# Optimization experiments

Hardware: AMD Instinct MI355X
Metric: run time of the kernel (lower is better)

Reference implementation:

```python
"""Hybrid post-norm decoder layer stack (DeepNorm residual scaling).

Each layer is ONE mixer sub-layer with three parallel branches fed by the same
residual-stream input x (already LayerNorm-ed by the previous layer's post-norm):
  A) mLSTM matrix memory (xLSTM), chunkwise-parallel with running-max stabiliser
  B) short gated depthwise width-3 causal convolution (LFM2 / Hymba style)
  C) 4-head cross-attention into 256 fixed memory tokens
One combined input projection supplies every branch's q/k/v/gates, a SiLU gate
path per branch and three per-channel sigmoid merge gates. Each branch is
projected to D_MODEL, the branches are merged by their sigmoid gates and summed,
then one output projection; x <- LayerNorm(alpha * x + sublayer(x)).

Inputs:  x (BATCH, SEQ, D_MODEL), mem (BATCH, MEM_LEN, D_MODEL), per-layer params
         stacked on a leading DEPTH axis.
Output:  (BATCH, SEQ, D_MODEL)
"""
import jax, jax.numpy as jnp
from jax import lax
import numpy as np

D_MODEL = 4096
BATCH = 4
SEQ = 2048
DEPTH = 1

MEM_LEN = 256
M_HEADS = 8
M_QK_DIM = 256
M_V_DIM = 512
M_QK = M_HEADS * M_QK_DIM
M_V = M_HEADS * M_V_DIM
CHUNK = 64
F_BIAS_LO = 3.0
F_BIAS_HI = 6.0
CONV_WIDTH = 2048
CONV_K = 3
X_HEADS = 4
X_HEAD_DIM = 512
X_W = X_HEADS * X_HEAD_DIM
N_BRANCH = 3
SPLIT_SIZES = (M_QK, M_QK, M_V, M_V, M_V, M_HEADS, M_HEADS,
               CONV_WIDTH, CONV_WIDTH, CONV_WIDTH, CONV_WIDTH,
               X_W, X_W, N_BRANCH * D_MODEL)
VALUE_SLOTS = (2, 9)
F_SLOT = 6
D_IN = sum(SPLIT_SIZES)
DEEPNORM_ALPHA = (2 * DEPTH) ** 0.25
DEEPNORM_BETA = (8 * DEPTH) ** -0.25
LN_EPS = 1e-5


def _layernorm(x, w, b):
    xf = x.astype(jnp.float32)
    mu = xf.mean(-1, keepdims=True)
    var = jnp.mean(jnp.square(xf - mu), -1, keepdims=True)
    return ((xf - mu) * lax.rsqrt(var + LN_EPS)).astype(x.dtype) * w + b


def _mlstm_chunk(carry, inp):
    c_st, n_st, m_st = carry
    q, k, v, ig, lf = inp
    L = q.shape[2]
    b = jnp.cumsum(lf, axis=-1)
    g = b[..., -1]
    causal = jnp.tril(jnp.ones((L, L), dtype=bool))
    log_d = jnp.where(causal, b[..., :, None] - b[..., None, :] + ig[..., None, :], -jnp.inf)
    m_inter = b + m_st[..., None]
    m_t = jnp.maximum(log_d.max(-1), m_inter)
    s = jnp.einsum('bhtk,bhjk->bhtj', q, k) * jnp.exp(log_d - m_t[..., None])
    inter = jnp.exp(m_inter - m_t)
    num = jnp.einsum('bhtj,bhjv->bhtv', s, v) + inter[..., None] * jnp.einsum('bhtk,bhkv->bhtv', q, c_st)
    den = s.sum(-1) + inter * jnp.einsum('bhtk,bhk->bht', q, n_st)
    h = num / jnp.maximum(jnp.abs(den), jnp.exp(-m_t))[..., None]
    w = g[..., None] - b + ig
    m_new = jnp.maximum(g + m_st, w.max(-1))
    decay = jnp.exp(g + m_st - m_new)
    wk = jnp.exp(w - m_new[..., None])[..., None] * k
    c_new = decay[..., None, None] * c_st + jnp.einsum('bhjk,bhjv->bhkv', wk, v)
    n_new = decay[..., None] * n_st + wk.sum(2)
    return (c_new, n_new, m_new), h


def _mlstm(q, k, v, i_pre, f_pre):
    Bsz, S, H, dk = q.shape
    dv = v.shape[-1]
    nc = S // CHUNK
    f32 = jnp.float32

    def to_chunks(t):
        t = t.astype(f32).reshape((Bsz, nc, CHUNK, H) + t.shape[3:])
        return jnp.moveaxis(jnp.moveaxis(t, 1, 0), 3, 2)

    qc = to_chunks(q) * (dk ** -0.5)
    kc, vc = to_chunks(k), to_chunks(v)
    ic = to_chunks(i_pre)
    fc = jax.nn.log_sigmoid(to_chunks(f_pre))
    init = (jnp.zeros((Bsz, H, dk, dv), f32), jnp.zeros((Bsz, H, dk), f32), jnp.zeros((Bsz, H), f32))
    _, hs = lax.scan(_mlstm_chunk, init, (qc, kc, vc, ic, fc))
    hs = jnp.moveaxis(jnp.moveaxis(hs, 0, 1), 3, 2)
    return hs.reshape(Bsz, S, H, dv)


def _layer(x, mem, w_in, b_in, conv_w, mh_norm_w, w_mem_kv, w_proj_m, w_proj_c, w_proj_x, w_out, ln_w, ln_b):
    Bsz, S, _ = x.shape
    u = x @ w_in + b_in
    idx = [int(t) for t in np.cumsum(SPLIT_SIZES)[:-1]]
    mq, mk, mv, mo, mz, mi, mf, cb, cc, cx, cz, xq, xz, gates = jnp.split(u, idx, axis=-1)

    hm = _mlstm(mq.reshape(Bsz, S, M_HEADS, M_QK_DIM), mk.reshape(Bsz, S, M_HEADS, M_QK_DIM),
                mv.reshape(Bsz, S, M_HEADS, M_V_DIM), mi, mf)
    mu = hm.mean(-1, keepdims=True)
    var = jnp.mean(jnp.square(hm - mu), -1, keepdims=True)
    hm = (hm - mu) * lax.rsqrt(var + LN_EPS)
    hm = hm.reshape(Bsz, S, M_V).astype(x.dtype) * mh_norm_w
    y_m = hm * jax.nn.sigmoid(mo) * jax.nn.silu(mz)

    conv_out = lax.conv_general_dilated(cc * cx, conv_w[:, None, :], window_strides=(1,),
                                        padding=[(CONV_K - 1, 0)],
                                        dimension_numbers=('NWC', 'WIO', 'NWC'),
                                        feature_group_count=CONV_WIDTH)
    y_c = cb * conv_out * jax.nn.silu(cz)

    kv = mem @ w_mem_kv
    k_mem, v_mem = jnp.split(kv, 2, axis=-1)
    q = xq.reshape(Bsz, S, X_HEADS, X_HEAD_DIM)
    k_mem = k_mem.reshape(Bsz, -1, X_HEADS, X_HEAD_DIM)
    v_mem = v_mem.reshape(Bsz, -1, X_HEADS, X_HEAD_DIM)
    scores = jnp.einsum('bshd,bmhd->bhsm', q, k_mem).astype(jnp.float32) * (X_HEAD_DIM ** -0.5)
    p = jax.nn.softmax(scores, axis=-1).astype(x.dtype)
    attn = jnp.einsum('bhsm,bmhd->bshd', p, v_mem).reshape(Bsz, S, X_W)
    y_x = attn * jax.nn.silu(xz)

    g_m, g_c, g_x = jnp.split(jax.nn.sigmoid(gates), N_BRANCH, axis=-1)
    merged = g_m * (y_m @ w_proj_m) + g_c * (y_c @ w_proj_c) + g_x * (y_x @ w_proj_x)
    out = merged @ w_out
    return _layernorm(DEEPNORM_ALPHA * x + out, ln_w, ln_b)


def setup_inputs(seed: int = 0) -> dict:
    key = jax.random.key(seed)
    ks = jax.random.split(key, 14)
    nrm = jax.random.normal
    beta = DEEPNORM_BETA
    col_scale = jnp.concatenate([jnp.full((s,), beta if i in VALUE_SLOTS else 1.0, jnp.float32)
                                 for i, s in enumerate(SPLIT_SIZES)])
    w_in = nrm(ks[0], (DEPTH, D_MODEL, D_IN), jnp.float32) * (D_MODEL ** -0.5) * col_scale
    f_off = sum(SPLIT_SIZES[:F_SLOT])
    b_in = 0.01 * nrm(ks[1], (DEPTH, D_IN), jnp.float32)
    b_in = b_in.at[:, f_off:f_off + M_HEADS].add(jnp.linspace(F_BIAS_LO, F_BIAS_HI, M_HEADS))
    conv_w = nrm(ks[2], (DEPTH, CONV_K, CONV_WIDTH), jnp.float32) * (CONV_K ** -0.5)
    mh_norm_w = 1.0 + 0.02 * nrm(ks[3], (DEPTH, M_V), jnp.float32)
    kv_scale = jnp.concatenate([jnp.ones((X_W,), jnp.float32), jnp.full((X_W,), beta, jnp.float32)])
    w_mem_kv = nrm(ks[4], (DEPTH, D_MODEL, 2 * X_W), jnp.float32) * (D_MODEL ** -0.5) * kv_scale
    w_proj_m = nrm(ks[5], (DEPTH, M_V, D_MODEL), jnp.float32) * (M_V ** -0.5) * beta
    w_proj_c = nrm(ks[6], (DEPTH, CONV_WIDTH, D_MODEL), jnp.float32) * (CONV_WIDTH ** -0.5) * beta
    w_proj_x = nrm(ks[7], (DEPTH, X_W, D_MODEL), jnp.float32) * (X_W ** -0.5) * beta
    w_out = nrm(ks[8], (DEPTH, D_MODEL, D_MODEL), jnp.float32) * (D_MODEL ** -0.5) * beta
    ln_w = 1.0 + 0.02 * nrm(ks[9], (DEPTH, D_MODEL), jnp.float32)
    ln_b = 0.02 * nrm(ks[10], (DEPTH, D_MODEL), jnp.float32)
    x = nrm(ks[11], (BATCH, SEQ, D_MODEL), jnp.float32)
    mem = nrm(ks[12], (BATCH, MEM_LEN, D_MODEL), jnp.float32)
    return {"x": x, "mem": mem, "w_in": w_in, "b_in": b_in, "conv_w": conv_w,
            "mh_norm_w": mh_norm_w, "w_mem_kv": w_mem_kv, "w_proj_m": w_proj_m,
            "w_proj_c": w_proj_c, "w_proj_x": w_proj_x, "w_out": w_out,
            "ln_w": ln_w, "ln_b": ln_b}


def reference(x, mem, w_in, b_in, conv_w, mh_norm_w, w_mem_kv, w_proj_m, w_proj_c, w_proj_x, w_out, ln_w, ln_b):
    for l in range(DEPTH):
        x = _layer(x, mem, w_in[l], b_in[l], conv_w[l], mh_norm_w[l], w_mem_kv[l],
                   w_proj_m[l], w_proj_c[l], w_proj_x[l], w_out[l], ln_w[l], ln_b[l])
    return x
```

## Files before the change

### kernel.hip

```cpp
#include <hip/hip_runtime.h>
#include <cstdio>
#include <cstdint>

#define LAS __attribute__((address_space(3)))
#define GAS __attribute__((address_space(1)))
typedef unsigned short bf16_t;
typedef short bf16x8 __attribute__((ext_vector_type(8)));
typedef float f32x4 __attribute__((ext_vector_type(4)));
typedef float f32x2 __attribute__((ext_vector_type(2)));
typedef unsigned u32x4 __attribute__((ext_vector_type(4)));
typedef unsigned u32x2 __attribute__((ext_vector_type(2)));

constexpr int NB = 4, SEQ = 2048, T = NB * SEQ, D = 4096;
constexpr int DIN = 40976, NU = 41216;
constexpr int MEMLEN = 256, TM = NB * MEMLEN;
constexpr int UQ = 0, UK = 2048, UV = 4096, UO = 8192, UZ = 12288, UCB = 16384, UCC = 18432, UCX = 20480, UCZ = 22528,
              UXQ = 24576, UXZ = 26624, UG = 28672, UI = 40960, UF = 40968;
constexpr float LN_EPS = 1e-5f;
constexpr float DN_ALPHA = 1.189207115002721f;

constexpr size_t MiB = 1u << 20;
constexpr size_t WS_CTL = 0, CTL_ZERO_BYTES = 1 * MiB;
constexpr size_t WS_BU = 1 * MiB;
constexpr size_t WS_XB = 2 * MiB;
constexpr size_t WS_MEMB = 66 * MiB;
constexpr size_t WS_WINT = 74 * MiB;
constexpr size_t WS_WKVT = 396 * MiB;
constexpr size_t WS_WPMT = 428 * MiB;
constexpr size_t WS_WPCXT = 460 * MiB;
constexpr size_t WS_WOT = 492 * MiB;
constexpr size_t WS_U = 524 * MiB;
constexpr size_t WS_KMEM = 1168 * MiB;
constexpr size_t WS_VT = 1172 * MiB;
constexpr size_t WS_SC = 1176 * MiB;
constexpr size_t WS_PB = 1208 * MiB;
constexpr size_t WS_HRAW = 1224 * MiB;
constexpr size_t WS_YM = 1288 * MiB;
constexpr size_t WS_YCX = 1352 * MiB;
constexpr size_t WS_MERGED = 1416 * MiB;
constexpr size_t WS_END = 1480 * MiB;
constexpr int CW_BAR = 4096;

constexpr int RING_BYTES = 131072;
constexpr int LDSCTL_OFF = RING_BYTES, MISC_OFF = LDSCTL_OFF + 320;
constexpr int EPI_OFF = RING_BYTES + 1024, EPI_WAVE_BYTES = 16 * 144;
constexpr int LDS_BYTES = 163840;
static_assert(EPI_OFF + 8 * EPI_WAVE_BYTES <= LDS_BYTES, "LDS map");
constexpr int NWAVES = 8;

__device__ __forceinline__ unsigned cvt_pk_bf16(float lo, float hi) { unsigned r; asm("v_cvt_pk_bf16_f32 %0, %1, %2" : "=v"(r) : "v"(lo), "v"(hi)); return r; }
__device__ __forceinline__ float bf_lo(unsigned w) { return __uint_as_float(w << 16); }
__device__ __forceinline__ float bf_hi(unsigned w) { return __uint_as_float(w & 0xffff0000u); }
__device__ __forceinline__ float bf2f(bf16_t h) { return __uint_as_float(((unsigned)h) << 16); }
__device__ __forceinline__ float sigmoidf_(float x) { return __builtin_amdgcn_rcpf(1.0f + __expf(-x)); }
__device__ __forceinline__ float wave_sum(float v) {
#pragma unroll
    for (int o = 1; o < 64; o <<= 1) v += __shfl_xor(v, o);
    return v;
}
__device__ __forceinline__ float wave_max(float v) {
#pragma unroll
    for (int o = 1; o < 64; o <<= 1) v = fmaxf(v, __shfl_xor(v, o));
    return v;
}
#define LDS_WAIT() asm volatile("s_waitcnt lgkmcnt(0)" ::: "memory")
#define VM_WAIT() asm volatile("s_waitcnt vmcnt(0)" ::: "memory")

namespace pg8 {
constexpr int BM = 256, BK = 64, HALF = 128, HTB = HALF * BK * 2, STAGE_BYTES = 8 * HTB;
__host__ __device__ __forceinline__ int lds_byte(int r, int c) { const int st = (r >> 4) * 2 + (c >> 5), rr = r & 15, cc = c & 31, ob = rr * 64 + cc * 2; return st * 1024 + (ob ^ (((ob >> 9) & 1) << 5)); }
__host__ __device__ __forceinline__ void stage_rc(int b, int& R, int& C) { const int st = b / 1024, sb = b % 1024, swz = sb ^ (((sb >> 9) & 1) << 5); R = (st >> 1) * 16 + swz / 64; C = (st & 1) * 32 + (swz % 64) / 2; }
__host__ __device__ __forceinline__ int perm32(int rho) { const int n = rho >> 4, i = rho & 15; return 8 * (i >> 2) + 4 * n + (i & 3); }

struct Unit { const char* A; const char* B; int nt, pm, pn, kind; };

__device__ __forceinline__ bool tile_map(long L, int nM, int nN, int& pm, int& pn) {
    const int nwg = nM * nN; if (L >= nwg) return false;
    int wgid = (int)L; { const int q = nwg / 8, r = nwg % 8, xcd = wgid % 8, off = wgid / 8; wgid = (xcd < r ? xcd * (q + 1) : r * (q + 1) + (xcd - r) * q) + off; }
    const int nig = 8 * nN, gid = wgid / nig, fm = gid * 8, gsz = (nM - fm) < 8 ? (nM - fm) : 8;
    pm = fm + ((wgid % nig) % gsz); pn = (wgid % nig) / gsz; return true;
}

template <class Epi, class Sched, bool ALIGN_EPI, bool SP2, bool APACK, bool BPACK>
// ... 161 lines not shown
        __builtin_amdgcn_s_waitcnt(0);
        unsigned nloc = b.st[0], nx = b.st[1];
        if (nloc == 0u) { xcd_barrier_complete(bar, b.x, nloc, nx); b.st[0] = nloc; b.st[1] = nx; }
        const unsigned old = xb_add(&bar[XB_XSUB(b.x)], 1u);
        const unsigned gen = old / nloc;
        if (old + 1u == (gen + 1u) * nloc) {
            __builtin_amdgcn_fence(__ATOMIC_RELEASE, "agent");
            asm volatile("s_waitcnt vmcnt(0)" ::: "memory");
            const unsigned og = xb_add(&bar[XB_TOP], 1u);
            const unsigned tg = og / nx;
            if (og + 1u == (tg + 1u) * nx) xb_add(&bar[XB_TOPGEN], 1u);
            else XB_SPIN(xb_ld(&bar[XB_TOPGEN]) == tg, bar);
            __builtin_amdgcn_fence(__ATOMIC_ACQUIRE, "agent");
            xb_add(&bar[XB_XGEN(b.x)], 1u);
            asm volatile("s_waitcnt vmcnt(0)" ::: "memory");
        } else {
            XB_SPIN(xb_ld(&bar[XB_XGEN(b.x)]) == gen, bar);
            __builtin_amdgcn_fence(__ATOMIC_ACQUIRE, "agent");
            asm volatile("s_waitcnt vmcnt(0)" ::: "memory");
        }
    }
    __syncthreads();
}

struct Params {
    const float *x, *mem, *w_in, *b_in, *conv_w, *mh_norm_w, *w_mem_kv, *w_proj_m, *w_proj_c, *w_proj_x, *w_out, *ln_w, *ln_b;
    float* out; unsigned char* ws;
    int ph_lo, ph_hi;
};

__device__ __forceinline__ void transpose_item_pk(const float* src, size_t src_ld, int col0, int ncv, unsigned char* img, int ktiles, int n0, int k0, LAS unsigned* scr, int lane, int kdst_off = 0) {
    const float* sp = src + (size_t)k0 * src_ld + col0 + lane;
    if (ncv > 0) {
#pragma unroll 8
        for (int i = 0; i < 32; ++i) {
            float a = 0.f, b = 0.f;
            if (lane < ncv) { a = sp[(size_t)(2 * i) * src_ld]; b = sp[(size_t)(2 * i + 1) * src_ld]; }
            scr[i * 66 + lane] = cvt_pk_bf16(a, b);
        }
    } else {
#pragma unroll 8
        for (int i = 0; i < 32; ++i) scr[i * 66 + lane] = 0u;
    }
    LDS_WAIT(); asm volatile("" ::: "memory");
    const int rr = lane >> 2, ch = lane & 3;
    unsigned char* blk = img + ((size_t)(2 * (n0 >> 8)) * ktiles + ((k0 + kdst_off) >> 6)) * PKB;
    const int wcs = (n0 >> 6) & 3;
#pragma unroll
    for (int sub = 0; sub < 8; ++sub) {
        const int grp = sub >> 2, np = (sub >> 1) & 1, k32 = sub & 1;
        const int nl = 32 * grp + 8 * (rr >> 2) + 4 * np + (rr & 3);
        const LAS unsigned* s = scr + (16 * k32 + 4 * ch) * 66 + nl;
        u32x4 o; o.x = s[0]; o.y = s[66]; o.z = s[132]; o.w = s[198];
        const int rho = 32 * wcs + 16 * np + rr;
        *(u32x4*)(blk + (size_t)grp * ktiles * PKB + pg8::lds_byte(rho, 32 * k32 + 8 * ch)) = o;
    }
    LDS_WAIT(); asm volatile("" ::: "memory");
}
__device__ __forceinline__ void cvt_item_pk(const float* src, unsigned char* img, int item, int lane) {
    const int rg = item >> 7, cg = item & 127, rr = lane >> 2, ch = lane & 3, row = rg * 16 + rr, col = cg * 32 + 8 * ch;
    const f32x4 a = *(const f32x4*)(src + (size_t)row * 4096 + col), b = *(const f32x4*)(src + (size_t)row * 4096 + col + 4);
    u32x4 o; o.x = cvt_pk_bf16(a[0], a[1]); o.y = cvt_pk_bf16(a[2], a[3]); o.z = cvt_pk_bf16(b[0], b[1]); o.w = cvt_pk_bf16(b[2], b[3]);
    *(u32x4*)(img + pk_off(row, col, 64)) = o;
}
__device__ __forceinline__ void p0_prologue(const Params& p, LAS unsigned char* lds, int gw, int NGW, int wave, int lane) {
    LAS unsigned* scr = (LAS unsigned*)(lds + wave * 8448);
    unsigned char* ws = p.ws;
    constexpr int I_IN = 64 * 644, I_KV = 64 * 64, I_PM = 64 * 64, I_PC = 32 * 64, I_PX = 32 * 64, I_O = 64 * 64;
    constexpr int NITEMS = I_IN + I_KV + I_PM + I_PC + I_PX + I_O;
    for (int it = gw; it < NITEMS; it += NGW) {
        int r = it;
        if (r < I_IN) { const int kb = r / 644, nb = r % 644, n0 = nb * 64; int col0, ncv;
            if (n0 < 16384) { col0 = n0; ncv = 64; } else if (n0 < 40960) { col0 = n0 + 16; ncv = 64; } else if (n0 == 40960) { col0 = 16384; ncv = 16; } else { col0 = 0; ncv = 0; }
            transpose_item_pk(p.w_in, DIN, col0, ncv, ws + WS_WINT, 64, n0, kb * 64, scr, lane); continue; }
        r -= I_IN;
        if (r < I_KV) { transpose_item_pk(p.w_mem_kv, 4096, (r % 64) * 64, 64, ws + WS_WKVT, 64, (r % 64) * 64, (r / 64) * 64, scr, lane); continue; }
        r -= I_KV;
        if (r < I_PM) { transpose_item_pk(p.w_proj_m, 4096, (r % 64) * 64, 64, ws + WS_WPMT, 64, (r % 64) * 64, (r / 64) * 64, scr, lane); continue; }
        r -= I_PM;
        if (r < I_PC) { transpose_item_pk(p.w_proj_c, 4096, (r % 64) * 64, 64, ws + WS_WPCXT, 64, (r % 64) * 64, (r / 64) * 64, scr, lane); continue; }
        r -= I_PC;
        if (r < I_PX) { transpose_item_pk(p.w_proj_x, 4096, (r % 64) * 64, 64, ws + WS_WPCXT, 64, (r % 64) * 64, (r / 64) * 64, scr, lane, 2048); continue; }
        r -= I_PX;
        transpose_item_pk(p.w_out, 4096, (r % 64) * 64, 64, ws + WS_WOT, 64, (r % 64) * 64, (r / 64) * 64, scr, lane);
    }
    for (int it = gw; it < (T / 16) * 128; it += NGW) cvt_item_pk(p.x, ws + WS_XB, it, lane);
    for (int it = gw; it < (TM / 16) * 128; it += NGW) cvt_item_pk(p.mem, ws + WS_MEMB, it, lane);
    float* BU = (float*)(ws + WS_BU);
    for (int c = gw * 64 + lane; c < NU; c += NGW * 64) {
        float v = 0.f;
        if (c < 16384) v = p.b_in[c]; else if (c < 40960) v = p.b_in[c + 16]; else if (c < 40976) v = p.b_in[16384 + (c - 40960)];
        BU[c] = v;
    }
}

__device__ __forceinline__ int act_of(int c0) {
    if (c0 >= UO && c0 < UZ) return 1;
    if (c0 >= UZ && c0 < UCB) return 2;
    if (c0 >= UCZ && c0 < UXQ) return 2;
    if (c0 >= UXZ && c0 < UG) return 2;
    if (c0 >= UG && c0 < UI) return 1;
    return 0;
}
struct SchedP1 {
    int G, c; const char *xb, *memb, *wint, *wkvt;
    __device__ __forceinline__ bool next(int i, Unit& u) const {
        long L = (long)i * G + c;
        if (L < 5152) { pg8::tile_map(L, 32, 161, u.pm, u.pn); u.A = xb + (size_t)u.pm * (128 * PKB); u.B = wint + (size_t)u.pn * (128 * PKB); u.nt = 64; u.kind = 0; return true; }
        L -= 5152;
        if (L < 64) { u.pm = (int)L / 16; u.pn = (int)L % 16; u.A = memb + (size_t)u.pm * (128 * PKB); u.B = wkvt + (size_t)u.pn * (128 * PKB); u.nt = 64; u.kind = 1; return true; }
        return false;
    }
};
struct EpiP1 {
    static constexpr bool PERM = true, KEEP = false;
    bf16_t* U; const float* bU; bf16_t* KMEM; bf16_t* VT; LAS unsigned char* lds;
    __device__ __forceinline__ void operator()(f32x4 (&acc)[2][2][4][2], const Unit& u, int wr, int wc, int fr, int fq) const {
        asm volatile("" : "+v"(fr), "+v"(fq));
#if defined(MK_PROBE_EPI_OFF)
        if (u.kind != 77) return;
// ... 281 lines not shown
#pragma unroll
        for (int j = 0; j < 4; ++j) {
            const unsigned kw[4] = {kk[j].x, kk[j].y, kk[j].z, kk[j].w}, qw[4] = {qq[j].x, qq[j].y, qq[j].z, qq[j].w};
#pragma unroll
            for (int e = 0; e < 4; ++e) {
                const int d = 8 * j + 2 * e;
                const float k0 = iw * bf_lo(kw[e]), k1 = iw * bf_hi(kw[e]), q0 = bf_lo(qw[e]), q1 = bf_hi(qw[e]);
                C[d] = fd * C[d] + k0 * vv; n[d] = fd * n[d] + k0; num += q0 * C[d]; den += q0 * n[d];
                C[d + 1] = fd * C[d + 1] + k1 * vv; n[d + 1] = fd * n[d + 1] + k1; num += q1 * C[d + 1]; den += q1 * n[d + 1];
            }
        }
        const int buf = t & 1;
        part[(buf * 8 + wave) * 64 + lane] = num; if (lane == 0) pden[buf * 8 + wave] = den;
        __syncthreads();
        if (wave == (t & 7)) {
            float nt_ = 0.f, dt_ = 0.f;
#pragma unroll
            for (int w = 0; w < 8; ++w) { nt_ += part[(buf * 8 + w) * 64 + lane]; dt_ += pden[buf * 8 + w]; }
            const float hv = nt_ / fmaxf(fabsf(dt_), __expf(-m));
            HR[(size_t)t * 4096] = (bf16_t)(cvt_pk_bf16(hv, 0.f) & 0xffffu);
        }
    }
    __syncthreads();
}

constexpr int ML_RS = 528, ML_VS = 160;
constexpr int ML_Q = 0, ML_K = 64 * ML_RS, ML_V = 2 * 64 * ML_RS, ML_VSC = ML_V + 64 * ML_VS, ML_CT = ML_VSC + 64 * ML_VS, ML_END = ML_CT + 80 * ML_RS;
static_assert(ML_END <= RING_BYTES, "mLSTM LDS map");
typedef short s16x4 __attribute__((ext_vector_type(4)));
__device__ __forceinline__ bf16x8 tr_pair(const LAS unsigned char* a0, const LAS unsigned char* a1) {
    const s16x4 lo = __builtin_amdgcn_ds_read_tr16_b64_v4i16((LAS s16x4*)a0), hi = __builtin_amdgcn_ds_read_tr16_b64_v4i16((LAS s16x4*)a1);
    return (bf16x8){lo[0], lo[1], lo[2], lo[3], hi[0], hi[1], hi[2], hi[3]};
}
__device__ __forceinline__ void mlstm_unit(const Params& p, LAS unsigned char* lds, int unit, int wave, int lane, int tid) {
    const int s = unit & 7, h = (unit >> 3) & 7, b = unit >> 6;
    const int g = lane >> 4, li = lane & 15, q4 = li >> 2, p4 = lane & 3;
    const int tt = wave >> 1, vh = wave & 1;
    const bf16_t* U = (const bf16_t*)(p.ws + WS_U) + (size_t)(b * SEQ) * NU;
    bf16_t* HR = (bf16_t*)(p.ws + WS_HRAW) + (size_t)(b * SEQ) * 4096 + h * 512 + s * 64;
    const int srow = tid >> 5, sch = tid & 31, vrow = tid >> 3, vch = tid & 7;
    for (int i = tid; i < (80 * ML_RS) / 16; i += NWAVES * 64) *(LAS u32x4*)(lds + ML_CT + 16 * i) = (u32x4){0u, 0u, 0u, 0u};
    if (tid < 64) {
        *(LAS u32x4*)(lds + ML_V + tid * ML_VS + 128) = (u32x4){0x3F80u, 0u, 0u, 0u}; *(LAS u32x4*)(lds + ML_V + tid * ML_VS + 144) = (u32x4){0u, 0u, 0u, 0u};
        *(LAS u32x4*)(lds + ML_VSC + tid * ML_VS + 128) = (u32x4){0u, 0u, 0u, 0u}; *(LAS u32x4*)(lds + ML_VSC + tid * ML_VS + 144) = (u32x4){0u, 0u, 0u, 0u};
    }
    f32x4 cacc[2][5];
#pragma unroll
    for (int a = 0; a < 2; ++a)
#pragma unroll
        for (int v = 0; v < 5; ++v) cacc[a][v] = (f32x4){0.f, 0.f, 0.f, 0.f};
    float m_st = 0.f;
    u32x4 rq[4], rk[4], rv; float ig_n, fp_n;
#define ML_PREFETCH(c) do { const bf16_t* base_ = U + (size_t)((c) * 64) * NU; \
        _Pragma("unroll") for (int i_ = 0; i_ < 4; ++i_) { rq[i_] = *(const u32x4*)(base_ + (size_t)(srow + 16 * i_) * NU + UQ + h * 256 + sch * 8); \
                                                          rk[i_] = *(const u32x4*)(base_ + (size_t)(srow + 16 * i_) * NU + UK + h * 256 + sch * 8); } \
        rv = *(const u32x4*)(base_ + (size_t)vrow * NU + UV + h * 512 + s * 64 + vch * 8); \
        ig_n = bf2f(base_[(size_t)lane * NU + UI + h]); fp_n = bf2f(base_[(size_t)lane * NU + UF + h]); } while (0)
    ML_PREFETCH(0);
    for (int c = 0; c < SEQ / 64; ++c) {
        const float ig = ig_n, fp = fp_n;
        const float lf = fminf(fp, 0.f) - log1pf(__expf(-fabsf(fp)));
        float bs = lf;
#pragma unroll
        for (int o = 1; o < 64; o <<= 1) { const float t_ = __shfl_up(bs, o); if (lane >= o) bs += t_; }
        const float Cj = ig - bs; float cm = Cj;
#pragma unroll
        for (int o = 1; o < 64; o <<= 1) { const float t_ = __shfl_up(cm, o); if (lane >= o) cm = fmaxf(cm, t_); }
        const float Mt = fmaxf(cm, m_st);
        const float gsum = __shfl(bs, 63), M63 = __shfl(Mt, 63);
        const float scale = __expf(Cj - M63), inter = __expf(m_st - Mt), emt = __expf(-(bs + Mt)), decay = __expf(m_st - M63);
        if (c > 0) {
#pragma unroll
            for (int a = 0; a < 2; ++a)
#pragma unroll
                for (int v = 0; v < 5; ++v) { u32x2 w; w.x = cvt_pk_bf16(cacc[a][v][0], cacc[a][v][1]); w.y = cvt_pk_bf16(cacc[a][v][2], cacc[a][v][3]);
                    *(LAS u32x2*)(lds + ML_CT + (16 * v + li) * ML_RS + (16 * (2 * wave + a) + 4 * g) * 2) = w; }
        }
#pragma unroll
        for (int i = 0; i < 4; ++i) { *(LAS u32x4*)(lds + ML_Q + (srow + 16 * i) * ML_RS + sch * 16) = rq[i]; *(LAS u32x4*)(lds + ML_K + (srow + 16 * i) * ML_RS + sch * 16) = rk[i]; }
        *(LAS u32x4*)(lds + ML_V + vrow * ML_VS + vch * 16) = rv;
        { const float sc = __shfl(scale, vrow); u32x4 o;
          o.x = cvt_pk_bf16(bf_lo(rv.x) * sc, bf_hi(rv.x) * sc); o.y = cvt_pk_bf16(bf_lo(rv.y) * sc, bf_hi(rv.y) * sc);
          o.z = cvt_pk_bf16(bf_lo(rv.z) * sc, bf_hi(rv.z) * sc); o.w = cvt_pk_bf16(bf_lo(rv.w) * sc, bf_hi(rv.w) * sc);
          *(LAS u32x4*)(lds + ML_VSC + vrow * ML_VS + vch * 16) = o; }
        if (tid < 64) *(LAS bf16_t*)(lds + ML_VSC + tid * ML_VS + 128) = (bf16_t)(cvt_pk_bf16(scale, 0.f) & 0xffffu);
        __syncthreads();
        if (c + 1 < SEQ / 64) ML_PREFETCH(c + 1);
        const int tcol = 16 * tt + li;
        const float Mt_t = __shfl(Mt, tcol), inter_t = __shfl(inter, tcol), emt_t = __shfl(emt, tcol);
        bf16x8 Bq[8]; f32x4 sacc[4];
#pragma unroll
        for (int j = 0; j < 4; ++j) sacc[j] = (f32x4){0.f, 0.f, 0.f, 0.f};
#pragma unroll
        for (int ks = 0; ks < 8; ++ks) {
            Bq[ks] = *(const LAS bf16x8*)(lds + ML_Q + tcol * ML_RS + g * 16 + ks * 64);
#pragma unroll
            for (int jt = 0; jt < 4; ++jt) if (jt <= tt) {
                const bf16x8 Ak = *(const LAS bf16x8*)(lds + ML_K + (16 * jt + li) * ML_RS + g * 16 + ks * 64);
                sacc[jt] = __builtin_amdgcn_mfma_f32_16x16x32_bf16(Ak, Bq[ks], sacc[jt], 0, 0, 0); }
        }
        bf16x8 sp[2];
#pragma unroll
        for (int ks2 = 0; ks2 < 2; ++ks2) {
            float sv[8];
#pragma unroll
            for (int e = 0; e < 8; ++e) { const int jt = 2 * ks2 + (e >> 2), j = 16 * jt + 4 * g + (e & 3);
                const float cj = __shfl(Cj, j);
                sv[e] = (j <= tcol) ? sacc[jt][e & 3] * __expf(cj - Mt_t) : 0.f; }
            const unsigned w0 = cvt_pk_bf16(sv[0], sv[1]), w1 = cvt_pk_bf16(sv[2], sv[3]), w2 = cvt_pk_bf16(sv[4], sv[5]), w3 = cvt_pk_bf16(sv[6], sv[7]);
            sp[ks2] = (bf16x8){(short)(w0 & 0xffff), (short)(w0 >> 16), (short)(w1 & 0xffff), (short)(w1 >> 16), (short)(w2 & 0xffff), (short)(w2 >> 16), (short)(w3 & 0xffff), (short)(w3 >> 16)};
        }
        f32x4 pacc[3];
#pragma unroll
        for (int a = 0; a < 3; ++a) pacc[a] = (f32x4){0.f, 0.f, 0.f, 0.f};
#pragma unroll
        for (int ks = 0; ks < 8; ++ks)
#pragma unroll
            for (int a = 0; a < 3; ++a) { const int vt = (a == 2) ? 4 : 2 * vh + a;
                const bf16x8 Ac = *(const LAS bf16x8*)(lds + ML_CT + (16 * vt + li) * ML_RS + g * 16 + ks * 64);
                pacc[a] = __builtin_amdgcn_mfma_f32_16x16x32_bf16(Ac, Bq[ks], pacc[a], 0, 0, 0); }
#pragma unroll
        for (int a = 0; a < 3; ++a) pacc[a] = pacc[a] * inter_t;
#pragma unroll
        for (int ks2 = 0; ks2 < 2; ++ks2)
#pragma unroll
            for (int a = 0; a < 3; ++a) { const int vt = (a == 2) ? 4 : 2 * vh + a;
                const LAS unsigned char* ad = lds + ML_V + (32 * ks2 + 4 * g + q4) * ML_VS + (16 * vt + 4 * p4) * 2;
                const bf16x8 Av = tr_pair(ad, ad + 16 * ML_VS);
                pacc[a] = __builtin_amdgcn_mfma_f32_16x16x32_bf16(Av, sp[ks2], pacc[a], 0, 0, 0); }
        { const float den = __shfl(pacc[2][0], li);
          const float inv = 1.0f / fmaxf(fabsf(den), emt_t);
          bf16_t* hp = HR + (size_t)(c * 64 + tcol) * 4096 + 4 * g;
#pragma unroll
          for (int a = 0; a < 2; ++a) { u32x2 w; w.x = cvt_pk_bf16(pacc[a][0] * inv, pacc[a][1] * inv); w.y = cvt_pk_bf16(pacc[a][2] * inv, pacc[a][3] * inv);
              *(u32x2*)(hp + 16 * (2 * vh + a)) = w; } }
#pragma unroll
        for (int a = 0; a < 2; ++a)
#pragma unroll
            for (int v = 0; v < 5; ++v) cacc[a][v] = cacc[a][v] * decay;
#pragma unroll
        for (int ks2 = 0; ks2 < 2; ++ks2) {
            bf16x8 Ak[2];
#pragma unroll
            for (int a = 0; a < 2; ++a) { const LAS unsigned char* ad = lds + ML_K + (32 * ks2 + 8 * g + q4) * ML_RS + (16 * (2 * wave + a) + 4 * p4) * 2; Ak[a] = tr_pair(ad, ad + 4 * ML_RS); }
#pragma unroll
            for (int v = 0; v < 5; ++v) { const LAS unsigned char* ad = lds + ML_VSC + (32 * ks2 + 8 * g + q4) * ML_VS + (16 * v + 4 * p4) * 2;
                const bf16x8 Bv = tr_pair(ad, ad + 4 * ML_VS);
#pragma unroll
                for (int a = 0; a < 2; ++a) cacc[a][v] = __builtin_amdgcn_mfma_f32_16x16x32_bf16(Ak[a], Bv, cacc[a][v], 0, 0, 0); }
        }
        m_st = gsum + M63;
        __syncthreads();
    }
#undef ML_PREFETCH
}

__global__ void __launch_bounds__(NWAVES * 64, 2) mk_fwd(Params p) {
    extern __shared__ __attribute__((aligned(16))) unsigned char lds_raw[];
    LAS unsigned char* lds = (LAS unsigned char*)lds_raw;
    volatile LAS unsigned* MISC = (volatile LAS unsigned*)(lds + MISC_OFF);
    const int tid = threadIdx.x, lane = tid & 63, wave = __builtin_amdgcn_readfirstlane(tid >> 6);
    const int G = gridDim.x, bx = blockIdx.x;
    const int vcu = (G % 8 == 0) ? (bx % 8) * (G / 8) + bx / 8 : bx;
    const int gw = vcu * NWAVES + wave, NGW = G * NWAVES;
    unsigned char* ws = p.ws;
    unsigned* ctl = (unsigned*)(ws + WS_CTL);
    for (int u = tid; u < 1024 / 4; u += NWAVES * 64) ((LAS unsigned*)(lds + LDSCTL_OFF))[u] = 0u;
    __syncthreads();
    const bool one_launch = (p.ph_lo == 0 && p.ph_hi >= 8);
    XcdBarrier bar; bar.bar = ctl + CW_BAR; bar.x = 0; bar.st = nullptr;
    if (one_launch) bar = xcd_barrier_post(ctl + CW_BAR, MISC + 8);
    const int lo = p.ph_lo, hi = p.ph_hi;
#define IN(k) (lo <= (k) && (k) < hi)
#ifndef MK_DUP
#define MK_DUP -1
#endif
#define REP(k) for (int rep_ = 0; rep_ < ((MK_DUP) == (k) ? 2 : 1); ++rep_)
#define GRID_BAR() do { if (one_launch) xcd_barrier(bar); } while (0)

    if (IN(0)) { REP(0) p0_prologue(p, lds, gw, NGW, wave, lane); GRID_BAR(); }
    if (IN(1)) {
        SchedP1 S{G, bx, (const char*)(ws + WS_XB), (const char*)(ws + WS_MEMB), (const char*)(ws + WS_WINT), (const char*)(ws + WS_WKVT)};
        EpiP1 E{(bf16_t*)(ws + WS_U), (const float*)(ws + WS_BU), (bf16_t*)(ws + WS_KMEM), (bf16_t*)(ws + WS_VT), lds};
        REP(1) pg8::gemm_phase<EpiP1, SchedP1, true, true, true, true>(lds, 64 * 16384, 64 * 16384, S, E);
        GRID_BAR();
    }
    if (IN(2)) {
        { SchedQK S{G, bx, (const char*)(ws + WS_U), (const char*)(ws + WS_KMEM)}; EpiSC E{(float*)(ws + WS_SC)};
          REP(2) pg8::gemm_phase<EpiSC, SchedQK, true, true, false, false>(lds, NU * 2, 4096, S, E); }
        REP(8) conv_phase(p, vcu * (NWAVES * 64) + tid, G * NWAVES * 64);
        __syncthreads();
        #if defined(MK_NAIVE_MLSTM)
        for (int unit = bx; unit < 256; unit += G) mlstm_naive(p, lds, unit, wave, lane);
#else
        REP(9) for (int unit = bx; unit < 256; unit += G) mlstm_unit(p, lds, unit, wave, lane, tid);
#endif
        GRID_BAR();
    }
    if (IN(3)) { REP(3) softmax_phase(p, gw, NGW, lane); REP(10) ym_phase(p, gw, NGW, lane); GRID_BAR(); }
    if (IN(4)) {
        SchedPV S{G, bx, (const char*)(ws + WS_PB), (const char*)(ws + WS_VT)}; EpiPV E{(const bf16_t*)(ws + WS_U), (bf16_t*)(ws + WS_YCX)};
        REP(4) pg8::gemm_phase<EpiPV, SchedPV, true, true, false, false>(lds, 2048, 2048, S, E);
        GRID_BAR();
    }
    if (IN(5)) {
        SchedMerge S{G, bx, (const char*)(ws + WS_YM), (const char*)(ws + WS_YCX), (const char*)(ws + WS_WPMT), (const char*)(ws + WS_WPCXT)};
        EpiMerge E{(const bf16_t*)(ws + WS_U), ws + WS_MERGED};
        REP(5) pg8::gemm_phase<EpiMerge, SchedMerge, true, true, true, true>(lds, 64 * 16384, 64 * 16384, S, E);
        GRID_BAR();
    }
    if (IN(6)) {
        SchedOut S{G, bx, (const char*)(ws + WS_MERGED), (const char*)(ws + WS_WOT)}; EpiOut E{p.x, p.out};
        REP(6) pg8::gemm_phase<EpiOut, SchedOut, true, true, true, true>(lds, 64 * 16384, 64 * 16384, S, E);
        GRID_BAR();
    }
    if (IN(7)) ln_phase(p, gw, NGW, lane);
#undef IN
#undef GRID_BAR
}

#ifndef MK_N_LAUNCHES
#define MK_N_LAUNCHES 1
#endif
extern "C" void kernel_launch(void* const* d_in, const int* in_sizes, int n_in, void* d_out, int out_size, void* d_ws, size_t ws_size, hipStream_t stream) {
    static int grid = 0;
    if (grid == 0) {
        if (n_in != 13 || out_size != T * D || ws_size < WS_END) { fprintf(stderr, "kernel_launch: unexpected shapes (n_in %d out %d ws %zu)\n", n_in, out_size, ws_size); grid = -1; return; }
        int dev = 0, cus = 0, per_cu = 0;
// ... 18 lines not shown
```

Baseline: 3.978 ms.

## Precompute mLSTM gate tables, software-pipeline chunk MFMAs, batch prologue conversion loads

The mLSTM unit now computes all cumulative log-forget, input-gate and running-max values for every chunk up front into LDS tables, replacing the per-chunk wave scans and shuffles. The chunk loop is restructured with sched barriers so K/C tile loads interleave with MFMA groups and the state update's transposed reads are issued early. The old zeroing of the state tile and the c>0 guard on the state write are removed, and the last chunk's prefetch is clamped to re-read the current chunk instead of being skipped. The prologue transpose and convert loops batch more non-temporal loads per item before converting. Units are also mapped through the XCD-aware block index. The larger register arrays and extra LDS tables raise register pressure.

After: 3.667 ms. 1.08x faster.

```diff
diff --git a/kernel.hip b/kernel.hip
--- a/kernel.hip
+++ b/kernel.hip
@@ -48,7 +48,9 @@
 static_assert(EPI_OFF + 8 * EPI_WAVE_BYTES <= LDS_BYTES, "LDS map");
 constexpr int NWAVES = 8;
 
-__device__ __forceinline__ unsigned cvt_pk_bf16(float lo, float hi) { unsigned r; asm("v_cvt_pk_bf16_f32 %0, %1, %2" : "=v"(r) : "v"(lo), "v"(hi)); return r; }
+typedef __bf16 bf16x2_t __attribute__((ext_vector_type(2)));
+__device__ __forceinline__ unsigned cvt_pk_bf16_asm(float lo, float hi) { unsigned r; asm("v_cvt_pk_bf16_f32 %0, %1, %2" : "=v"(r) : "v"(lo), "v"(hi)); return r; }
+__device__ __forceinline__ unsigned cvt_pk_bf16(float lo, float hi) { const bf16x2_t v = __builtin_convertvector((f32x2){lo, hi}, bf16x2_t); return __builtin_bit_cast(unsigned, v); }
 __device__ __forceinline__ float bf_lo(unsigned w) { return __uint_as_float(w << 16); }
 __device__ __forceinline__ float bf_hi(unsigned w) { return __uint_as_float(w & 0xffff0000u); }
 __device__ __forceinline__ float bf2f(bf16_t h) { return __uint_as_float(((unsigned)h) << 16); }
@@ -276,12 +278,11 @@
 __device__ __forceinline__ void transpose_item_pk(const float* src, size_t src_ld, int col0, int ncv, unsigned char* img, int ktiles, int n0, int k0, LAS unsigned* scr, int lane, int kdst_off = 0) {
     const float* sp = src + (size_t)k0 * src_ld + col0 + lane;
     if (ncv > 0) {
-#pragma unroll 8
-        for (int i = 0; i < 32; ++i) {
-            float a = 0.f, b = 0.f;
-            if (lane < ncv) { a = sp[(size_t)(2 * i) * src_ld]; b = sp[(size_t)(2 * i + 1) * src_ld]; }
-            scr[i * 66 + lane] = cvt_pk_bf16(a, b);
-        }
+        float a[32], b[32];
+#pragma unroll
+        for (int i = 0; i < 32; ++i) { a[i] = 0.f; b[i] = 0.f; if (lane < ncv) { a[i] = __builtin_nontemporal_load(sp + (size_t)(2 * i) * src_ld); b[i] = __builtin_nontemporal_load(sp + (size_t)(2 * i + 1) * src_ld); } }
+#pragma unroll
+        for (int i = 0; i < 32; ++i) scr[i * 66 + lane] = cvt_pk_bf16_asm(a[i], b[i]);
     } else {
 #pragma unroll 8
         for (int i = 0; i < 32; ++i) scr[i * 66 + lane] = 0u;
@@ -302,10 +303,15 @@
     LDS_WAIT(); asm volatile("" ::: "memory");
 }
 __device__ __forceinline__ void cvt_item_pk(const float* src, unsigned char* img, int item, int lane) {
-    const int rg = item >> 7, cg = item & 127, rr = lane >> 2, ch = lane & 3, row = rg * 16 + rr, col = cg * 32 + 8 * ch;
-    const f32x4 a = *(const f32x4*)(src + (size_t)row * 4096 + col), b = *(const f32x4*)(src + (size_t)row * 4096 + col + 4);
-    u32x4 o; o.x = cvt_pk_bf16(a[0], a[1]); o.y = cvt_pk_bf16(a[2], a[3]); o.z = cvt_pk_bf16(b[0], b[1]); o.w = cvt_pk_bf16(b[2], b[3]);
-    *(u32x4*)(img + pk_off(row, col, 64)) = o;
+    const int rg = item >> 5, cg4 = item & 31, rr = lane >> 2, ch = lane & 3, row = rg * 16 + rr;
+    f32x4 a[4], b[4];
+#pragma unroll
+    for (int q = 0; q < 4; ++q) { const int col = (cg4 * 4 + q) * 32 + 8 * ch;
+        a[q] = __builtin_nontemporal_load((const f32x4*)(src + (size_t)row * 4096 + col)); b[q] = __builtin_nontemporal_load((const f32x4*)(src + (size_t)row * 4096 + col + 4)); }
+#pragma unroll
+    for (int q = 0; q < 4; ++q) { const int col = (cg4 * 4 + q) * 32 + 8 * ch;
+        u32x4 o; o.x = cvt_pk_bf16_asm(a[q][0], a[q][1]); o.y = cvt_pk_bf16_asm(a[q][2], a[q][3]); o.z = cvt_pk_bf16_asm(b[q][0], b[q][1]); o.w = cvt_pk_bf16_asm(b[q][2], b[q][3]);
+        *(u32x4*)(img + pk_off(row, col, 64)) = o; }
 }
 __device__ __forceinline__ void p0_prologue(const Params& p, LAS unsigned char* lds, int gw, int NGW, int wave, int lane) {
     LAS unsigned* scr = (LAS unsigned*)(lds + wave * 8448);
@@ -328,8 +334,8 @@
         r -= I_PX;
         transpose_item_pk(p.w_out, 4096, (r % 64) * 64, 64, ws + WS_WOT, 64, (r % 64) * 64, (r / 64) * 64, scr, lane);
     }
-    for (int it = gw; it < (T / 16) * 128; it += NGW) cvt_item_pk(p.x, ws + WS_XB, it, lane);
-    for (int it = gw; it < (TM / 16) * 128; it += NGW) cvt_item_pk(p.mem, ws + WS_MEMB, it, lane);
+    for (int it = gw; it < (T / 16) * 32; it += NGW) cvt_item_pk(p.x, ws + WS_XB, it, lane);
+    for (int it = gw; it < (TM / 16) * 32; it += NGW) cvt_item_pk(p.mem, ws + WS_MEMB, it, lane);
     float* BU = (float*)(ws + WS_BU);
     for (int c = gw * 64 + lane; c < NU; c += NGW * 64) {
         float v = 0.f;
@@ -677,6 +683,8 @@
     const s16x4 lo = __builtin_amdgcn_ds_read_tr16_b64_v4i16((LAS s16x4*)a0), hi = __builtin_amdgcn_ds_read_tr16_b64_v4i16((LAS s16x4*)a1);
     return (bf16x8){lo[0], lo[1], lo[2], lo[3], hi[0], hi[1], hi[2], hi[3]};
 }
+constexpr int ML_TAB_BS = EPI_OFF, ML_TAB_CJ = EPI_OFF + 8192, ML_TAB_CM = EPI_OFF + 16384, ML_TAB_MST = EPI_OFF + 24576;
+static_assert(ML_TAB_MST + 256 <= LDS_BYTES, "mLSTM gate tables");
 __device__ __forceinline__ void mlstm_unit(const Params& p, LAS unsigned char* lds, int unit, int wave, int lane, int tid) {
     const int s = unit & 7, h = (unit >> 3) & 7, b = unit >> 6;
     const int g = lane >> 4, li = lane & 15, q4 = li >> 2, p4 = lane & 3;
@@ -684,120 +692,139 @@
     const bf16_t* U = (const bf16_t*)(p.ws + WS_U) + (size_t)(b * SEQ) * NU;
     bf16_t* HR = (bf16_t*)(p.ws + WS_HRAW) + (size_t)(b * SEQ) * 4096 + h * 512 + s * 64;
     const int srow = tid >> 5, sch = tid & 31, vrow = tid >> 3, vch = tid & 7;
-    for (int i = tid; i < (80 * ML_RS) / 16; i += NWAVES * 64) *(LAS u32x4*)(lds + ML_CT + 16 * i) = (u32x4){0u, 0u, 0u, 0u};
+    LAS float* tBS = (LAS float*)(lds + ML_TAB_BS); LAS float* tCJ = (LAS float*)(lds + ML_TAB_CJ); LAS float* tCM = (LAS float*)(lds + ML_TAB_CM); LAS float* tMST = (LAS float*)(lds + ML_TAB_MST);
     if (tid < 64) {
         *(LAS u32x4*)(lds + ML_V + tid * ML_VS + 128) = (u32x4){0x3F80u, 0u, 0u, 0u}; *(LAS u32x4*)(lds + ML_V + tid * ML_VS + 144) = (u32x4){0u, 0u, 0u, 0u};
         *(LAS u32x4*)(lds + ML_VSC + tid * ML_VS + 128) = (u32x4){0u, 0u, 0u, 0u}; *(LAS u32x4*)(lds + ML_VSC + tid * ML_VS + 144) = (u32x4){0u, 0u, 0u, 0u};
     }
+    for (int cc = wave; cc < SEQ / 64; cc += NWAVES) {
+        const size_t tok = (size_t)(cc * 64 + lane);
+        const float ig = bf2f(U[tok * NU + UI + h]), fp = bf2f(U[tok * NU + UF + h]);
+        const float lf = fminf(fp, 0.f) - log1pf(__expf(-fabsf(fp)));
+        float bs = lf;
+#pragma unroll
+        for (int o = 1; o < 64; o <<= 1) { const float t_ = __shfl_up(bs, o); if (lane >= o) bs += t_; }
+        const float Cj = ig - bs; float cm = Cj;
+#pragma unroll
+        for (int o = 1; o < 64; o <<= 1) { const float t_ = __shfl_up(cm, o); if (lane >= o) cm = fmaxf(cm, t_); }
+        tBS[cc * 64 + lane] = bs; tCJ[cc * 64 + lane] = Cj; tCM[cc * 64 + lane] = cm;
+    }
+    __syncthreads();
+    if (tid == 0) { float m = 0.f; for (int c = 0; c < SEQ / 64; ++c) { tMST[c] = m; m = tBS[c * 64 + 63] + fmaxf(tCM[c * 64 + 63], m); } }
     f32x4 cacc[2][5];
 #pragma unroll
     for (int a = 0; a < 2; ++a)
 #pragma unroll
         for (int v = 0; v < 5; ++v) cacc[a][v] = (f32x4){0.f, 0.f, 0.f, 0.f};
-    float m_st = 0.f;
-    u32x4 rq[4], rk[4], rv; float ig_n, fp_n;
+    u32x4 rq[4], rk[4], rv;
 #define ML_PREFETCH(c) do { const bf16_t* base_ = U + (size_t)((c) * 64) * NU; \
         _Pragma("unroll") for (int i_ = 0; i_ < 4; ++i_) { rq[i_] = *(const u32x4*)(base_ + (size_t)(srow + 16 * i_) * NU + UQ + h * 256 + sch * 8); \
                                                           rk[i_] = *(const u32x4*)(base_ + (size_t)(srow + 16 * i_) * NU + UK + h * 256 + sch * 8); } \
-        rv = *(const u32x4*)(base_ + (size_t)vrow * NU + UV + h * 512 + s * 64 + vch * 8); \
-        ig_n = bf2f(base_[(size_t)lane * NU + UI + h]); fp_n = bf2f(base_[(size_t)lane * NU + UF + h]); } while (0)
+        rv = *(const u32x4*)(base_ + (size_t)vrow * NU + UV + h * 512 + s * 64 + vch * 8); } while (0)
+#define ML_SB __builtin_amdgcn_sched_barrier(0)
+#define ML_LDK(dst, jt) do { _Pragma("unroll") for (int ks_ = 0; ks_ < 8; ++ks_) dst[ks_] = *(const LAS bf16x8*)(lds + ML_K + (16 * (jt) + li) * ML_RS + g * 16 + ks_ * 64); } while (0)
+#define ML_LDC(dst, vt) do { _Pragma("unroll") for (int ks_ = 0; ks_ < 8; ++ks_) dst[ks_] = *(const LAS bf16x8*)(lds + ML_CT + (16 * (vt) + li) * ML_RS + g * 16 + ks_ * 64); } while (0)
+#define ML_MMA8(acc, A, B) do { _Pragma("unroll") for (int ks_ = 0; ks_ < 8; ++ks_) acc = __builtin_amdgcn_mfma_f32_16x16x32_bf16(A[ks_], B[ks_], acc, 0, 0, 0); } while (0)
     ML_PREFETCH(0);
+    __syncthreads();
+    const int tcol = 16 * tt + li;
     for (int c = 0; c < SEQ / 64; ++c) {
-        const float ig = ig_n, fp = fp_n;
-        const float lf = fminf(fp, 0.f) - log1pf(__expf(-fabsf(fp)));
-        float bs = lf;
-#pragma unroll
-        for (int o = 1; o < 64; o <<= 1) { const float t_ = __shfl_up(bs, o); if (lane >= o) bs += t_; }
-        const float Cj = ig - bs; float cm = Cj;
-#pragma unroll
-        for (int o = 1; o < 64; o <<= 1) { const float t_ = __shfl_up(cm, o); if (lane >= o) cm = fmaxf(cm, t_); }
-        const float Mt = fmaxf(cm, m_st);
-        const float gsum = __shfl(bs, 63), M63 = __shfl(Mt, 63);
-        const float scale = __expf(Cj - M63), inter = __expf(m_st - Mt), emt = __expf(-(bs + Mt)), decay = __expf(m_st - M63);
-        if (c > 0) {
-#pragma unroll
-            for (int a = 0; a < 2; ++a)
-#pragma unroll
-                for (int v = 0; v < 5; ++v) { u32x2 w; w.x = cvt_pk_bf16(cacc[a][v][0], cacc[a][v][1]); w.y = cvt_pk_bf16(cacc[a][v][2], cacc[a][v][3]);
-                    *(LAS u32x2*)(lds + ML_CT + (16 * v + li) * ML_RS + (16 * (2 * wave + a) + 4 * g) * 2) = w; }
-        }
+        const float mst = tMST[c], M63 = fmaxf(tCM[c * 64 + 63], mst), decay = __expf(mst - M63);
+        const float Mt_t = fmaxf(tCM[c * 64 + tcol], mst), inter_t = __expf(mst - Mt_t), emt_t = __expf(-(tBS[c * 64 + tcol] + Mt_t));
+#pragma unroll
+        for (int a = 0; a < 2; ++a)
+#pragma unroll
+            for (int v = 0; v < 5; ++v) { u32x2 w; w.x = cvt_pk_bf16(cacc[a][v][0], cacc[a][v][1]); w.y = cvt_pk_bf16(cacc[a][v][2], cacc[a][v][3]);
+                *(LAS u32x2*)(lds + ML_CT + (16 * v + li) * ML_RS + (16 * (2 * wave + a) + 4 * g) * 2) = w; }
 #pragma unroll
         for (int i = 0; i < 4; ++i) { *(LAS u32x4*)(lds + ML_Q + (srow + 16 * i) * ML_RS + sch * 16) = rq[i]; *(LAS u32x4*)(lds + ML_K + (srow + 16 * i) * ML_RS + sch * 16) = rk[i]; }
         *(LAS u32x4*)(lds + ML_V + vrow * ML_VS + vch * 16) = rv;
-        { const float sc = __shfl(scale, vrow); u32x4 o;
+        { const float sc = __expf(tCJ[c * 64 + vrow] - M63); u32x4 o;
           o.x = cvt_pk_bf16(bf_lo(rv.x) * sc, bf_hi(rv.x) * sc); o.y = cvt_pk_bf16(bf_lo(rv.y) * sc, bf_hi(rv.y) * sc);
           o.z = cvt_pk_bf16(bf_lo(rv.z) * sc, bf_hi(rv.z) * sc); o.w = cvt_pk_bf16(bf_lo(rv.w) * sc, bf_hi(rv.w) * sc);
           *(LAS u32x4*)(lds + ML_VSC + vrow * ML_VS + vch * 16) = o; }
-        if (tid < 64) *(LAS bf16_t*)(lds + ML_VSC + tid * ML_VS + 128) = (bf16_t)(cvt_pk_bf16(scale, 0.f) & 0xffffu);
+        if (tid < 64) *(LAS bf16_t*)(lds + ML_VSC + tid * ML_VS + 128) = (bf16_t)(cvt_pk_bf16(__expf(tCJ[c * 64 + tid] - M63), 0.f) & 0xffffu);
         __syncthreads();
-        if (c + 1 < SEQ / 64) ML_PREFETCH(c + 1);
-        const int tcol = 16 * tt + li;
-        const float Mt_t = __shfl(Mt, tcol), inter_t = __shfl(inter, tcol), emt_t = __shfl(emt, tcol);
-        bf16x8 Bq[8]; f32x4 sacc[4];
+        { const int cn = (c + 1 < SEQ / 64) ? c + 1 : c; ML_PREFETCH(cn); }
+        bf16x8 Bq[8], A0[8], A1[8]; f32x4 sacc[4], pacc[3], cj4[4];
 #pragma unroll
         for (int j = 0; j < 4; ++j) sacc[j] = (f32x4){0.f, 0.f, 0.f, 0.f};
 #pragma unroll
-        for (int ks = 0; ks < 8; ++ks) {
-            Bq[ks] = *(const LAS bf16x8*)(lds + ML_Q + tcol * ML_RS + g * 16 + ks * 64);
-#pragma unroll
-            for (int jt = 0; jt < 4; ++jt) if (jt <= tt) {
-                const bf16x8 Ak = *(const LAS bf16x8*)(lds + ML_K + (16 * jt + li) * ML_RS + g * 16 + ks * 64);
-                sacc[jt] = __builtin_amdgcn_mfma_f32_16x16x32_bf16(Ak, Bq[ks], sacc[jt], 0, 0, 0); }
-        }
+        for (int a = 0; a < 3; ++a) pacc[a] = (f32x4){0.f, 0.f, 0.f, 0.f};
+#pragma unroll
+        for (int ks = 0; ks < 8; ++ks) Bq[ks] = *(const LAS bf16x8*)(lds + ML_Q + tcol * ML_RS + g * 16 + ks * 64);
+        ML_LDK(A0, 0); ML_SB;
+        ML_LDK(A1, 1); ML_MMA8(sacc[0], A0, Bq); ML_SB;
+        ML_LDK(A0, 2); ML_MMA8(sacc[1], A1, Bq); ML_SB;
+        ML_LDK(A1, 3); ML_MMA8(sacc[2], A0, Bq); ML_SB;
+        ML_LDC(A0, 2 * vh);
+#pragma unroll
+        for (int jt = 0; jt < 4; ++jt) cj4[jt] = *(const LAS f32x4*)(tCJ + c * 64 + 16 * jt + 4 * g);
+        ML_MMA8(sacc[3], A1, Bq); ML_SB;
+        ML_LDC(A1, 2 * vh + 1); ML_MMA8(pacc[0], A0, Bq); ML_SB;
+        ML_LDC(A0, 4); ML_MMA8(pacc[1], A1, Bq); ML_SB;
+        bf16x8 Av[2][3];
+#pragma unroll
+        for (int ks2 = 0; ks2 < 2; ++ks2)
+#pragma unroll
+            for (int a = 0; a < 3; ++a) { const int vt = (a == 2) ? 4 : 2 * vh + a;
+                const LAS unsigned char* ad = lds + ML_V + (32 * ks2 + 4 * g + q4) * ML_VS + (16 * vt + 4 * p4) * 2;
+                Av[ks2][a] = tr_pair(ad, ad + 16 * ML_VS); }
+        ML_MMA8(pacc[2], A0, Bq);
         bf16x8 sp[2];
 #pragma unroll
         for (int ks2 = 0; ks2 < 2; ++ks2) {
             float sv[8];
 #pragma unroll
             for (int e = 0; e < 8; ++e) { const int jt = 2 * ks2 + (e >> 2), j = 16 * jt + 4 * g + (e & 3);
-                const float cj = __shfl(Cj, j);
-                sv[e] = (j <= tcol) ? sacc[jt][e & 3] * __expf(cj - Mt_t) : 0.f; }
+                sv[e] = (j <= tcol) ? sacc[jt][e & 3] * __expf(cj4[jt][e & 3] - Mt_t) : 0.f; }
             const unsigned w0 = cvt_pk_bf16(sv[0], sv[1]), w1 = cvt_pk_bf16(sv[2], sv[3]), w2 = cvt_pk_bf16(sv[4], sv[5]), w3 = cvt_pk_bf16(sv[6], sv[7]);
             sp[ks2] = (bf16x8){(short)(w0 & 0xffff), (short)(w0 >> 16), (short)(w1 & 0xffff), (short)(w1 >> 16), (short)(w2 & 0xffff), (short)(w2 >> 16), (short)(w3 & 0xffff), (short)(w3 >> 16)};
         }
-        f32x4 pacc[3];
-#pragma unroll
-        for (int a = 0; a < 3; ++a) pacc[a] = (f32x4){0.f, 0.f, 0.f, 0.f};
-#pragma unroll
-        for (int ks = 0; ks < 8; ++ks)
-#pragma unroll
-            for (int a = 0; a < 3; ++a) { const int vt = (a == 2) ? 4 : 2 * vh + a;
-                const bf16x8 Ac = *(const LAS bf16x8*)(lds + ML_CT + (16 * vt + li) * ML_RS + g * 16 + ks * 64);
-                pacc[a] = __builtin_amdgcn_mfma_f32_16x16x32_bf16(Ac, Bq[ks], pacc[a], 0, 0, 0); }
+        ML_SB;
+        bf16x8 Ck[2], Cv[5];
+#pragma unroll
+        for (int a = 0; a < 2; ++a) { const LAS unsigned char* ad = lds + ML_K + (8 * g + q4) * ML_RS + (16 * (2 * wave + a) + 4 * p4) * 2; Ck[a] = tr_pair(ad, ad + 4 * ML_RS); }
+#pragma unroll
+        for (int v = 0; v < 5; ++v) { const LAS unsigned char* ad = lds + ML_VSC + (8 * g + q4) * ML_VS + (16 * v + 4 * p4) * 2; Cv[v] = tr_pair(ad, ad + 4 * ML_VS); }
 #pragma unroll
         for (int a = 0; a < 3; ++a) pacc[a] = pacc[a] * inter_t;
 #pragma unroll
         for (int ks2 = 0; ks2 < 2; ++ks2)
 #pragma unroll
-            for (int a = 0; a < 3; ++a) { const int vt = (a == 2) ? 4 : 2 * vh + a;
-                const LAS unsigned char* ad = lds + ML_V + (32 * ks2 + 4 * g + q4) * ML_VS + (16 * vt + 4 * p4) * 2;
-                const bf16x8 Av = tr_pair(ad, ad + 16 * ML_VS);
-                pacc[a] = __builtin_amdgcn_mfma_f32_16x16x32_bf16(Av, sp[ks2], pacc[a], 0, 0, 0); }
+            for (int a = 0; a < 3; ++a) pacc[a] = __builtin_amdgcn_mfma_f32_16x16x32_bf16(Av[ks2][a], sp[ks2], pacc[a], 0, 0, 0);
+#pragma unroll
+        for (int a = 0; a < 2; ++a)
+#pragma unroll
+            for (int v = 0; v < 5; ++v) cacc[a][v] = cacc[a][v] * decay;
+        ML_SB;
+        bf16x8 Dk[2], Dv[5];
+#pragma unroll
+        for (int a = 0; a < 2; ++a) { const LAS unsigned char* ad = lds + ML_K + (32 + 8 * g + q4) * ML_RS + (16 * (2 * wave + a) + 4 * p4) * 2; Dk[a] = tr_pair(ad, ad + 4 * ML_RS); }
+#pragma unroll
+        for (int v = 0; v < 5; ++v) { const LAS unsigned char* ad = lds + ML_VSC + (32 + 8 * g + q4) * ML_VS + (16 * v + 4 * p4) * 2; Dv[v] = tr_pair(ad, ad + 4 * ML_VS); }
+#pragma unroll
+        for (int v = 0; v < 5; ++v)
+#pragma unroll
+            for (int a = 0; a < 2; ++a) cacc[a][v] = __builtin_amdgcn_mfma_f32_16x16x32_bf16(Ck[a], Cv[v], cacc[a][v], 0, 0, 0);
         { const float den = __shfl(pacc[2][0], li);
           const float inv = 1.0f / fmaxf(fabsf(den), emt_t);
           bf16_t* hp = HR + (size_t)(c * 64 + tcol) * 4096 + 4 * g;
 #pragma unroll
           for (int a = 0; a < 2; ++a) { u32x2 w; w.x = cvt_pk_bf16(pacc[a][0] * inv, pacc[a][1] * inv); w.y = cvt_pk_bf16(pacc[a][2] * inv, pacc[a][3] * inv);
               *(u32x2*)(hp + 16 * (2 * vh + a)) = w; } }
-#pragma unroll
-        for (int a = 0; a < 2; ++a)
-#pragma unroll
-            for (int v = 0; v < 5; ++v) cacc[a][v] = cacc[a][v] * decay;
-#pragma unroll
-        for (int ks2 = 0; ks2 < 2; ++ks2) {
-            bf16x8 Ak[2];
-#pragma unroll
-            for (int a = 0; a < 2; ++a) { const LAS unsigned char* ad = lds + ML_K + (32 * ks2 + 8 * g + q4) * ML_RS + (16 * (2 * wave + a) + 4 * p4) * 2; Ak[a] = tr_pair(ad, ad + 4 * ML_RS); }
-#pragma unroll
-            for (int v = 0; v < 5; ++v) { const LAS unsigned char* ad = lds + ML_VSC + (32 * ks2 + 8 * g + q4) * ML_VS + (16 * v + 4 * p4) * 2;
-                const bf16x8 Bv = tr_pair(ad, ad + 4 * ML_VS);
-#pragma unroll
-                for (int a = 0; a < 2; ++a) cacc[a][v] = __builtin_amdgcn_mfma_f32_16x16x32_bf16(Ak[a], Bv, cacc[a][v], 0, 0, 0); }
-        }
-        m_st = gsum + M63;
+        ML_SB;
+#pragma unroll
+        for (int v = 0; v < 5; ++v)
+#pragma unroll
+            for (int a = 0; a < 2; ++a) cacc[a][v] = __builtin_amdgcn_mfma_f32_16x16x32_bf16(Dk[a], Dv[v], cacc[a][v], 0, 0, 0);
         __syncthreads();
     }
 #undef ML_PREFETCH
+#undef ML_SB
+#undef ML_LDK
+#undef ML_LDC
+#undef ML_MMA8
 }
 
 __global__ void __launch_bounds__(NWAVES * 64, 2) mk_fwd(Params p) {
@@ -838,7 +865,7 @@
         #if defined(MK_NAIVE_MLSTM)
         for (int unit = bx; unit < 256; unit += G) mlstm_naive(p, lds, unit, wave, lane);
 #else
-        REP(9) for (int unit = bx; unit < 256; unit += G) mlstm_unit(p, lds, unit, wave, lane, tid);
+        REP(9) for (int unit = vcu; unit < 256; unit += G) mlstm_unit(p, lds, unit, wave, lane, tid);
 #endif
         GRID_BAR();
     }
```
